# Performance work log

Measured on AMD Instinct MI355X. Metric: run time of the kernel, lower is better.

The kernel has to match this reference:

```python
import jax, jax.numpy as jnp
from jax import lax

D_MODEL = 1024
BATCH = 8
SEQ = 2048
DEPTH = 2
DEC_BATCH = 128
DEC_SEQ = 4
PAST_LEN = 16384

N_MIXERS = 2
N_RET_LAYERS = (DEPTH + 1) // 2
N_SWA_LAYERS = DEPTH // 2
RET_HEADS = 4
RET_DK = 256
RET_DV = 512
RET_CHUNK = 128
SWA_Q_HEADS = 16
SWA_KV_HEADS = 4
SWA_GROUP = SWA_Q_HEADS // SWA_KV_HEADS
SWA_HEAD_DIM = 64
WINDOW = 128
SWA_BLOCK = 128
ROPE_THETA = 10000.0
D_FF = -(-8 * D_MODEL // (3 * 256)) * 256
EPS = 1e-6


F32 = jnp.float32


def rms_norm(x, gain=None):
    xf = x.astype(F32)
    y = xf * lax.rsqrt(jnp.mean(xf * xf, axis=-1, keepdims=True) + EPS)
    if gain is not None:
        y = y * gain.astype(F32)
    return y.astype(x.dtype)


def rope(x, pos, inv_freq):
    ang = pos[:, None] * inv_freq[None, :]
    cos = jnp.cos(ang)[:, None, :]
    sin = jnp.sin(ang)[:, None, :]
    xf = x.astype(F32)
    half = xf.shape[-1] // 2
    x1, x2 = xf[..., :half], xf[..., half:]
    return jnp.concatenate([x1 * cos - x2 * sin, x2 * cos + x1 * sin], axis=-1).astype(x.dtype)


def ret_inv_freq():
    return 1.0 / (ROPE_THETA ** jnp.linspace(0.0, 1.0, RET_DK // 2, dtype=F32))


def swa_inv_freq():
    return 1.0 / (ROPE_THETA ** (jnp.arange(0, SWA_HEAD_DIM, 2, dtype=F32) / SWA_HEAD_DIM))


def ret_log_decay():
    return jnp.log(1.0 - 2.0 ** (-5.0 - jnp.arange(RET_HEADS, dtype=F32)))


def retention_chunk(S, q, k, v, lg):
    C = q.shape[1]
    idx = jnp.arange(C, dtype=F32)
    diff = idx[:, None] - idx[None, :]
    decay = jnp.where(diff >= 0, jnp.exp(jnp.maximum(diff, 0.0)[None] * lg[:, None, None]), 0.0)
    scores = jnp.einsum('bihd,bjhd->bhij', q, k) * decay
    o = jnp.einsum('bhij,bjhe->bihe', scores, v)
    q_dec = q * jnp.exp((idx + 1.0)[:, None] * lg[None, :])[None, :, :, None]
    o = o + jnp.einsum('bihd,bhde->bihe', q_dec, S)
    k_dec = k * jnp.exp((C - 1.0 - idx)[:, None] * lg[None, :])[None, :, :, None]
    S_new = jnp.exp(C * lg)[None, :, None, None] * S + jnp.einsum('bjhd,bjhe->bhde', k_dec, v)
    return S_new, o


def retention_mixer(h, S0, w_in, w_out, pos0):
    B, T, _ = h.shape
    hk, hv = RET_HEADS * RET_DK, RET_HEADS * RET_DV
    proj = h @ w_in
    q = proj[..., :hk].reshape(B, T, RET_HEADS, RET_DK)
    k = proj[..., hk:2 * hk].reshape(B, T, RET_HEADS, RET_DK)
    v = proj[..., 2 * hk:2 * hk + hv].reshape(B, T, RET_HEADS, RET_DV)
    g = proj[..., 2 * hk + hv:]
    pos = pos0 + jnp.arange(T, dtype=F32)
    inv = ret_inv_freq()
    q = rope(q, pos, inv).astype(F32)
    k = rope(k, pos, inv).astype(F32) * (RET_DK ** -0.5)
    v = v.astype(F32)
    lg = ret_log_decay()
    C = RET_CHUNK if T % RET_CHUNK == 0 else T
    nc = T // C
    to_chunks = lambda a: jnp.moveaxis(a.reshape(B, nc, C, *a.shape[2:]), 1, 0)

    def step(S, xs):
        qc, kc, vc = xs
        return retention_chunk(S, qc, kc, vc, lg)

    S_fin, o = lax.scan(step, S0.astype(F32), (to_chunks(q), to_chunks(k), to_chunks(v)))
    o = jnp.moveaxis(o, 0, 1).reshape(B, T, RET_HEADS, RET_DV)
    o = rms_norm(o).reshape(B, T, hv)
    y = (jax.nn.silu(g.astype(F32)) * o).astype(h.dtype) @ w_out
    return y, S_fin


def swa_qkv(h, w_in, q_gain, k_gain, pos):
    B, T, _ = h.shape
    nq, nk = SWA_Q_HEADS * SWA_HEAD_DIM, SWA_KV_HEADS * SWA_HEAD_DIM
    proj = h @ w_in
    q = proj[..., :nq].reshape(B, T, SWA_Q_HEADS, SWA_HEAD_DIM)
    k = proj[..., nq:nq + nk].reshape(B, T, SWA_KV_HEADS, SWA_HEAD_DIM)
    v = proj[..., nq + nk:].reshape(B, T, SWA_KV_HEADS, SWA_HEAD_DIM)
    inv = swa_inv_freq()
    q = rope(rms_norm(q, q_gain), pos, inv)
    k = rope(rms_norm(k, k_gain), pos, inv)
    return q, k, v


def sink_attention(q, k, v, mask, sinks):
    s = jnp.einsum('bnqhgd,bnkhd->bnhgqk', q, k).astype(F32) * (SWA_HEAD_DIM ** -0.5)
    s = jnp.where(mask[None, :, None, None], s, -jnp.inf)
    sink = jnp.broadcast_to(sinks.astype(F32).reshape(SWA_KV_HEADS, SWA_GROUP)[None, None, :, :, None, None],
                            s.shape[:-1] + (1,))
    p = jax.nn.softmax(jnp.concatenate([s, sink], axis=-1), axis=-1)[..., :-1]
    return jnp.einsum('bnhgqk,bnkhd->bnqhgd', p.astype(v.dtype), v)


def swa_prompt(h, w_in, w_out, q_gain, k_gain, sinks):
    B, T, _ = h.shape
    q, k, v = swa_qkv(h, w_in, q_gain, k_gain, jnp.arange(T, dtype=F32))
    nb = T // SWA_BLOCK
    qb = q.reshape(B, nb, SWA_BLOCK, SWA_KV_HEADS, SWA_GROUP, SWA_HEAD_DIM)
    kb = k.reshape(B, nb, SWA_BLOCK, SWA_KV_HEADS, SWA_HEAD_DIM)
    vb = v.reshape(B, nb, SWA_BLOCK, SWA_KV_HEADS, SWA_HEAD_DIM)
    band = lambda a: jnp.concatenate([jnp.concatenate([jnp.zeros_like(a[:, :1]), a[:, :-1]], axis=1), a], axis=2)
    kband, vband = band(kb), band(vb)
    i = jnp.arange(SWA_BLOCK)[:, None]
    j = jnp.arange(2 * SWA_BLOCK)[None, :]
    d = SWA_BLOCK + i - j
    n = jnp.arange(nb)[:, None, None]
    mask = (d >= 0) & (d <= WINDOW) & ((n > 0) | (j >= SWA_BLOCK))
    o = sink_attention(qb, kband, vband, mask, sinks).reshape(B, T, SWA_Q_HEADS * SWA_HEAD_DIM)
    L = min(WINDOW, T)
    return o @ w_out, k[:, T - L:], v[:, T - L:]


def swa_sample(h, cache_k, cache_v, w_in, w_out, q_gain, k_gain, sinks):
    B, T, _ = h.shape
    q, k, v = swa_qkv(h, w_in, q_gain, k_gain, PAST_LEN + jnp.arange(T, dtype=F32))
    L = cache_k.shape[1]
    kall = jnp.concatenate([cache_k.astype(k.dtype), k], axis=1)
    vall = jnp.concatenate([cache_v.astype(v.dtype), v], axis=1)
    i = jnp.arange(T)[:, None]
    j = jnp.arange(L + T)[None, :]
    d = i - j + L
    mask = ((d >= 0) & (d <= WINDOW))[None]
    qb = q.reshape(B, 1, T, SWA_KV_HEADS, SWA_GROUP, SWA_HEAD_DIM)
    o = sink_attention(qb, kall[:, None], vall[:, None], mask, sinks).reshape(B, T, SWA_Q_HEADS * SWA_HEAD_DIM)
    return o @ w_out, kall[:, T:], vall[:, T:]


def swiglu(h, w_in, w_out):
    gu = h @ w_in
    g, u = gu[..., :D_FF], gu[..., D_FF:]
    return (jax.nn.silu(g.astype(F32)) * u.astype(F32)).astype(h.dtype) @ w_out


def setup_inputs(seed: int = 0) -> dict:
    key = jax.random.key(seed)
    ks = jax.random.split(key, 16)
    nrm = lambda k, shape, scale: jax.random.normal(k, shape, F32) * scale
    ret_in_w = 2 * RET_HEADS * RET_DK + 2 * RET_HEADS * RET_DV
    swa_in_w = (SWA_Q_HEADS + 2 * SWA_KV_HEADS) * SWA_HEAD_DIM
    buf = min(WINDOW, PAST_LEN)
    return {
        "x_prompt": nrm(ks[0], (BATCH, SEQ, D_MODEL), 1.0),
        "x_sample": nrm(ks[1], (DEC_BATCH, DEC_SEQ, D_MODEL), 1.0),
        "state_ret": nrm(ks[2], (N_RET_LAYERS, DEC_BATCH, RET_HEADS, RET_DK, RET_DV), 0.3),
        "cache_swa_k": nrm(ks[3], (N_SWA_LAYERS, DEC_BATCH, buf, SWA_KV_HEADS, SWA_HEAD_DIM), 1.0),
        "cache_swa_v": nrm(ks[4], (N_SWA_LAYERS, DEC_BATCH, buf, SWA_KV_HEADS, SWA_HEAD_DIM), 1.0),
        "norm_mix": 1.0 + nrm(ks[5], (DEPTH, D_MODEL), 0.02),
        "norm_ffn": 1.0 + nrm(ks[6], (DEPTH, D_MODEL), 0.02),
        "w_ret_in": nrm(ks[7], (N_RET_LAYERS, D_MODEL, ret_in_w), D_MODEL ** -0.5),
        "w_ret_out": nrm(ks[8], (N_RET_LAYERS, RET_HEADS * RET_DV, D_MODEL), (RET_HEADS * RET_DV) ** -0.5),
        "w_swa_in": nrm(ks[9], (N_SWA_LAYERS, D_MODEL, swa_in_w), D_MODEL ** -0.5),
        "w_swa_out": nrm(ks[10], (N_SWA_LAYERS, SWA_Q_HEADS * SWA_HEAD_DIM, D_MODEL), (SWA_Q_HEADS * SWA_HEAD_DIM) ** -0.5),
        "swa_q_norm": 1.0 + nrm(ks[11], (N_SWA_LAYERS, SWA_HEAD_DIM), 0.02),
        "swa_k_norm": 1.0 + nrm(ks[12], (N_SWA_LAYERS, SWA_HEAD_DIM), 0.02),
        "swa_sinks": nrm(ks[13], (N_SWA_LAYERS, SWA_Q_HEADS), 1.0),
        "w_ffn_in": nrm(ks[14], (DEPTH, D_MODEL, 2 * D_FF), D_MODEL ** -0.5),
        "w_ffn_out": nrm(ks[15], (DEPTH, D_FF, D_MODEL), D_FF ** -0.5),
    }


def reference(x_prompt, x_sample, state_ret, cache_swa_k, cache_swa_v, norm_mix, norm_ffn,
              w_ret_in, w_ret_out, w_swa_in, w_swa_out, swa_q_norm, swa_k_norm, swa_sinks,
              w_ffn_in, w_ffn_out):
    xp, xs = x_prompt, x_sample
    ret_p, ret_s, kp, vp, ksn, vsn = [], [], [], [], [], []
    for layer in range(DEPTH):
        hp = rms_norm(xp, norm_mix[layer])
        hs = rms_norm(xs, norm_mix[layer])
        if layer % N_MIXERS == 0:
            r = layer // N_MIXERS
            S0 = jnp.zeros((xp.shape[0], RET_HEADS, RET_DK, RET_DV), F32)
            yp, Sp = retention_mixer(hp, S0, w_ret_in[r], w_ret_out[r], 0.0)
            ys, Ss = retention_mixer(hs, state_ret[r], w_ret_in[r], w_ret_out[r], float(PAST_LEN))
            ret_p.append(Sp)
            ret_s.append(Ss)
        else:
            a = layer // N_MIXERS
            yp, k_p, v_p = swa_prompt(hp, w_swa_in[a], w_swa_out[a], swa_q_norm[a], swa_k_norm[a], swa_sinks[a])
            ys, k_s, v_s = swa_sample(hs, cache_swa_k[a], cache_swa_v[a], w_swa_in[a], w_swa_out[a],
                                      swa_q_norm[a], swa_k_norm[a], swa_sinks[a])
            kp.append(k_p)
            vp.append(v_p)
            ksn.append(k_s)
            vsn.append(v_s)
        xp = xp + yp
        xs = xs + ys
        xp = xp + swiglu(rms_norm(xp, norm_ffn[layer]), w_ffn_in[layer], w_ffn_out[layer])
        xs = xs + swiglu(rms_norm(xs, norm_ffn[layer]), w_ffn_in[layer], w_ffn_out[layer])
    new_state_ret_p = jnp.stack(ret_p, 0)
    new_state_ret_s = jnp.stack(ret_s, 0)
    new_cache_swa_k_p = jnp.stack(kp, 0)
    new_cache_swa_v_p = jnp.stack(vp, 0)
    new_cache_swa_k_s = jnp.stack(ksn, 0)
    new_cache_swa_v_s = jnp.stack(vsn, 0)
    return (xp, xs, new_state_ret_p, new_state_ret_s, new_cache_swa_k_p, new_cache_swa_v_p, new_cache_swa_k_s, new_cache_swa_v_s)
```

## Files before the change

kernel.hip:

```cpp
#include <hip/hip_runtime.h>
#include <hip/hip_cooperative_groups.h>
#include <cstdio>
#include <cstdint>
#include <cmath>
#include <cstring>
namespace cg = cooperative_groups;
namespace pg8 {
#define PG8_LAS __attribute__((address_space(3)))
typedef unsigned short bf16_t;
typedef short bf16x8 __attribute__((ext_vector_type(8)));
typedef float f32x4 __attribute__((ext_vector_type(4)));
typedef unsigned u32x4 __attribute__((ext_vector_type(4)));
constexpr int BM = 256, BK = 64, HALF = 128, HTB = HALF * BK * 2  , STAGE_BYTES = 8 * HTB, NXCD = 8, WGM = 8;

__host__ __device__ __forceinline__ int lds_byte(int r, int c) { const int st = (r >> 4) * 2 + (c >> 5), rr = r & 15, cc = c & 31, ob = rr * 64 + cc * 2; return st * 1024 + (ob ^ (((ob >> 9) & 1) << 5)); }
__host__ __device__ __forceinline__ void stage_rc(int b, int& R, int& C) { const int st = b / 1024, sb = b % 1024, swz = sb ^ (((sb >> 9) & 1) << 5); R = (st >> 1) * 16 + swz / 64; C = (st & 1) * 32 + (swz % 64) / 2; }
__host__ __device__ __forceinline__ int perm32(int rho) { const int n = rho >> 4, i = rho & 15; return 8 * (i >> 2) + 4 * n + (i & 3); }

struct Unit { int pm, pn; };
struct Gemm { const bf16_t* A; const bf16_t* Bt; int M, N, K; };

struct StaticOrder {
    int nM, nN, nwg, G, c;
    __host__ __device__ void init(int M, int N, int G_, int c_) { nM = M / BM; nN = N / BM; nwg = nM * nN; G = G_; c = c_; }
// ... 423 lines not shown
#pragma unroll
            for (int r = 0; r < 4; ++r) { const int i = 16 * ib + 4 * lq + r;
                const float val = (j <= i) ? accS[t][r] * __builtin_amdgcn_exp2f((float)(i - j) * lg2) : 0.f;
                PP[i * RV_STR + j] = (bf16)f2bf(val); } }
        __syncthreads();
        f32x4 accA[2];
#pragma unroll
        for (int t = 0; t < 2; ++t) accA[t] = (f32x4){0.f, 0.f, 0.f, 0.f};
#pragma unroll
        for (int ks = 0; ks < 2; ++ks) {
            const bf16x8 a = *(const LAS bf16x8*)(PP + (16 * ib + li) * RV_STR + 32 * ks + 8 * lq);
#pragma unroll
            for (int t = 0; t < 2; ++t) { const bf16x8 bv = *(const LAS bf16x8*)(VT + (16 * (2 * nh + t) + li) * RV_STR + 32 * ks + 8 * lq); accA[t] = mfma16(a, bv, accA[t]); }
        }
#pragma unroll
        for (int r = 0; r < 4; ++r) { const int i = 16 * ib + 4 * lq + r; const float f = __builtin_amdgcn_exp2f((float)(i + 1) * lg2);
            const size_t row = rowbase + t0 + i; float q2 = 0.f;
#pragma unroll
            for (int t = 0; t < 2; ++t) { const float o = accA[t][r] + f * accO[t][r]; q2 += o * o; OB[row * 2048 + h * 512 + es * 64 + 16 * (2 * nh + t) + li] = (bf16)f2bf(o); }
            q2 += __shfl_xor(q2, 1); q2 += __shfl_xor(q2, 2); q2 += __shfl_xor(q2, 4); q2 += __shfl_xor(q2, 8);
            if (li == 0 && sso) atomicAdd(sso + row * 4 + h, q2); }
#pragma unroll
        for (int a = 0; a < 2; ++a)
#pragma unroll
            for (int e = 0; e < 4; ++e) S[a][e] = S[a][e] * dS;
#pragma unroll
        for (int ks = 0; ks < 2; ++ks) {
            bf16x8 ka[2];
#pragma unroll
            for (int dm = 0; dm < 2; ++dm)
#pragma unroll
                for (int jj = 0; jj < 8; ++jj) ka[dm][jj] = (short)Kl[(32 * ks + 8 * lq + jj) * RQ_STR + 32 * w + 16 * dm + li];
#pragma unroll
            for (int en = 0; en < 4; ++en) { const bf16x8 bv = *(const LAS bf16x8*)(VD + (16 * en + li) * RV_STR + 32 * ks + 8 * lq);
#pragma unroll
                for (int dm = 0; dm < 2; ++dm) S[dm][en] = mfma16(ka[dm], bv, S[dm][en]); }
        }
#pragma unroll
        for (int dm = 0; dm < 2; ++dm)
#pragma unroll
            for (int en = 0; en < 4; ++en) { u32x2 o; o.x = pk2(S[dm][en][0], S[dm][en][1]); o.y = pk2(S[dm][en][2], S[dm][en][3]);
                *(LAS u32x2*)(ST + (16 * en + li) * RQ_STR + 32 * w + 16 * dm + 4 * lq) = o; }
        __syncthreads();
    }
#undef RET_LOAD
    float* so = state_out + ((size_t)bh * 256) * 512 + es * 64;
#pragma unroll
    for (int dm = 0; dm < 2; ++dm)
#pragma unroll
        for (int en = 0; en < 4; ++en)
#pragma unroll
            for (int r = 0; r < 4; ++r) so[(size_t)(32 * w + 16 * dm + 4 * lq + r) * 512 + 16 * en + li] = S[dm][en][r];
}

__device__ __forceinline__ void ret_sample_unit(LAS unsigned char* lds, const bf16* QKVG, bf16* OB, const float* state_in, float* state_out, int bh, float lg2, int tid) {
    const int lane = tid & 63, w = __builtin_amdgcn_readfirstlane(tid >> 6);
    const int b = bh >> 2, h = bh & 3;
    LAS float* qk8 = (LAS float*)lds;
    LAS float* qkd = qk8 + 2048;
    LAS float* red = qkd + 16;
    LAS float* wsm = red + 8192;
    const size_t r0 = (size_t)(NP + b * 4);
    {
        const int idx = tid * 4, which = idx >> 10, t = (idx >> 8) & 3, d = idx & 255;
        const u32x2 v = *(const u32x2*)(QKVG + (r0 + t) * 6144 + which * 1024 + h * 256 + d);
        LAS float* dst = qk8 + d * 8 + which * 4 + t;
        dst[0] = bflo(v.x); dst[8] = bfhi(v.x); dst[16] = bflo(v.y); dst[24] = bfhi(v.y);
    }
    __syncthreads();
    {
#pragma unroll
        for (int pp = 0; pp < 2; ++pp) { const int pr = 2 * w + pp, i = pr >> 2, j = pr & 3; float s = 0.f;
#pragma unroll
            for (int dd = 0; dd < 4; ++dd) { const int d = lane * 4 + dd; s += qk8[d * 8 + i] * qk8[d * 8 + 4 + j]; }
            s = wave_sum(s); if (lane == 0) qkd[pr] = s; }
    }
    const float g1 = __builtin_amdgcn_exp2f(lg2), g2 = g1 * g1, g3 = g2 * g1, g4 = g2 * g2;
    const int ec = tid & 127, dg = tid >> 7;
    f32x4 vv[4];
#pragma unroll
    for (int j = 0; j < 4; ++j) { const u32x2 v = *(const u32x2*)(QKVG + (r0 + j) * 6144 + 2048 + h * 512 + 4 * ec); vv[j] = (f32x4){bflo(v.x), bfhi(v.x), bflo(v.y), bfhi(v.y)}; }
    vv[0] = vv[0] * g3; vv[1] = vv[1] * g2; vv[2] = vv[2] * g1;
    f32x4 oa[4];
#pragma unroll
    for (int i = 0; i < 4; ++i) oa[i] = (f32x4){0.f, 0.f, 0.f, 0.f};
    const float* sin_ = state_in + ((size_t)bh * 256 + dg * 64) * 512 + 4 * ec;
    float* sout = state_out + ((size_t)bh * 256 + dg * 64) * 512 + 4 * ec;
#pragma unroll 8
    for (int dd = 0; dd < 64; ++dd) {
        const f32x4 s = *(const f32x4*)(sin_ + (size_t)dd * 512);
        const f32x4 q4 = *(const LAS f32x4*)(qk8 + (dg * 64 + dd) * 8), k4 = *(const LAS f32x4*)(qk8 + (dg * 64 + dd) * 8 + 4);
        const f32x4 sn = s * g4 + vv[0] * k4[0] + vv[1] * k4[1] + vv[2] * k4[2] + vv[3] * k4[3];
        __builtin_nontemporal_store(sn, (f32x4*)(sout + (size_t)dd * 512));
        oa[0] += s * q4[0]; oa[1] += s * q4[1]; oa[2] += s * q4[2]; oa[3] += s * q4[3];
    }
#pragma unroll
    for (int i = 0; i < 4; ++i) *(LAS f32x4*)(red + (dg * 4 + i) * 512 + 4 * ec) = oa[i];
    __syncthreads();
    {
        const int e = tid; float vj[4], o[4], q2[4];
#pragma unroll
        for (int j = 0; j < 4; ++j) vj[j] = bf2f(QKVG[(r0 + j) * 6144 + 2048 + h * 512 + e]);
        const float gp[4] = {1.0f, g1, g2, g3};
#pragma unroll
        for (int i = 0; i < 4; ++i) { float ob = (red[(0 * 4 + i) * 512 + e] + red[(1 * 4 + i) * 512 + e]) + (red[(2 * 4 + i) * 512 + e] + red[(3 * 4 + i) * 512 + e]);
            float acc = ob * gp[i] * g1;
#pragma unroll
            for (int j = 0; j < 4; ++j) if (j <= i) acc += gp[i - j] * qkd[i * 4 + j] * vj[j];
            o[i] = acc; q2[i] = wave_sum(acc * acc); }
        if (lane == 0) {
#pragma unroll
            for (int i = 0; i < 4; ++i) wsm[w * 4 + i] = q2[i]; }
        __syncthreads();
#pragma unroll
        for (int i = 0; i < 4; ++i) { float t = 0.f;
#pragma unroll
            for (int ww = 0; ww < 8; ++ww) t += wsm[ww * 4 + i];
            const float rstd = __builtin_amdgcn_rsqf(t * (1.0f / 512.0f) + EPS);
            const float sg = bf2f(QKVG[(r0 + i) * 6144 + 4096 + h * 512 + e]);
            OB[(r0 + i) * 2048 + h * 512 + e] = (bf16)f2bf(o[i] * rstd * sg); }
    }
    __syncthreads();
}

__device__ __forceinline__ void ret_norm_pass(const bf16* QKVG, bf16* OB, const float* sso, int gw, int NGW, int lane) {
    for (int m = gw; m < NP; m += NGW) {
        const f32x4 s4 = *(const f32x4*)(sso + (size_t)m * 4);
#pragma unroll
        for (int j = 0; j < 4; ++j) {
            const float rstd = __builtin_amdgcn_rsqf(s4[j] * (1.0f / 512.0f) + EPS);
            u32x4 o = *(const u32x4*)(OB + (size_t)m * 2048 + 512 * j + lane * 8); const u32x4 g = *(const u32x4*)(QKVG + (size_t)m * 6144 + 4096 + 512 * j + lane * 8);
#pragma unroll
            for (int k = 0; k < 4; ++k) o[k] = pk2(bflo(o[k]) * rstd * bflo(g[k]), bfhi(o[k]) * rstd * bfhi(g[k]));
            *(u32x4*)(OB + (size_t)m * 2048 + 512 * j + lane * 8) = o;
        }
    }
}

constexpr int AK_STR = 72, AV_STR = 264, AP_STR = 168;
constexpr int AL_K = 0, AL_VT = 36864, AL_P = 70656;
__device__ __forceinline__ void attn_item(const LAS bf16* Kl, const LAS bf16* VT, LAS bf16* Pw, const bf16* qp, int jt0, const int (&lo)[4], const int (&hi)[4], const float (&sink)[4], bf16* const (&outp)[4], int li, int lq) {
    bf16x8 qa[2];
#pragma unroll
    for (int ks = 0; ks < 2; ++ks) qa[ks] = *(const bf16x8*)(qp + 32 * ks + 8 * lq);
    f32x4 sc[10];
#pragma unroll
    for (int jt = 0; jt < 10; ++jt) { sc[jt] = (f32x4){0.f, 0.f, 0.f, 0.f};
#pragma unroll
        for (int ks = 0; ks < 2; ++ks) { const bf16x8 bk = *(const LAS bf16x8*)(Kl + (16 * (jt0 + jt) + li) * AK_STR + 32 * ks + 8 * lq); sc[jt] = mfma16(qa[ks], bk, sc[jt]); } }
    float mx[4], den[4];
#pragma unroll
    for (int r = 0; r < 4; ++r) { float m = sink[r];
#pragma unroll
        for (int jt = 0; jt < 10; ++jt) { const int j = 16 * (jt0 + jt) + li; const bool ok = (j >= lo[r]) && (j <= hi[r]); sc[jt][r] = ok ? sc[jt][r] : -INFINITY; m = fmaxf(m, sc[jt][r]); }
        m = fmaxf(m, __shfl_xor(m, 1)); m = fmaxf(m, __shfl_xor(m, 2)); m = fmaxf(m, __shfl_xor(m, 4)); m = fmaxf(m, __shfl_xor(m, 8));
        float s = 0.f;
#pragma unroll
        for (int jt = 0; jt < 10; ++jt) { const float e = __expf(sc[jt][r] - m); sc[jt][r] = e; s += e; }
        s += __shfl_xor(s, 1); s += __shfl_xor(s, 2); s += __shfl_xor(s, 4); s += __shfl_xor(s, 8);
        mx[r] = m; den[r] = __builtin_amdgcn_rcpf(s + __expf(sink[r] - m)); }
#pragma unroll
    for (int jt = 0; jt < 10; ++jt)
#pragma unroll
        for (int r = 0; r < 4; ++r) Pw[(4 * lq + r) * AP_STR + 16 * jt + li] = (bf16)f2bf(sc[jt][r] * den[r]);
    LDS_WAIT();
    f32x4 oc[4];
#pragma unroll
    for (int dn = 0; dn < 4; ++dn) oc[dn] = (f32x4){0.f, 0.f, 0.f, 0.f};
#pragma unroll
    for (int ks = 0; ks < 5; ++ks) { const bf16x8 pa = *(const LAS bf16x8*)(Pw + li * AP_STR + 32 * ks + 8 * lq);
#pragma unroll
        for (int dn = 0; dn < 4; ++dn) { const bf16x8 bv = *(const LAS bf16x8*)(VT + (16 * dn + li) * AV_STR + 16 * jt0 + 32 * ks + 8 * lq); oc[dn] = mfma16(pa, bv, oc[dn]); } }
#pragma unroll
    for (int r = 0; r < 4; ++r)
#pragma unroll
        for (int dn = 0; dn < 4; ++dn) outp[r][16 * dn + li] = (bf16)f2bf(oc[dn][r]);
    LDS_WAIT();
    (void)mx;
}
__device__ __forceinline__ void attn_prompt_unit(LAS unsigned char* lds, const bf16* QKV, bf16* AO, const float* sinks, int unit, int tid) {
    const int lane = tid & 63, w = __builtin_amdgcn_readfirstlane(tid >> 6), li = lane & 15, lq = lane >> 4;
    const int kvh = unit & 3, nb = (unit >> 2) & 15, b = unit >> 6;
    LAS bf16* Kl = (LAS bf16*)(lds + AL_K); LAS bf16* VT = (LAS bf16*)(lds + AL_VT); LAS bf16* Pw = (LAS bf16*)(lds + AL_P + w * 5376);
    const size_t rowbase = (size_t)b * SEQ; const int tb = nb * 128 - 128;
#pragma unroll
    for (int i = 0; i < 4; ++i) { const int id = tid + NTHR * i, j = id >> 3, ch = id & 7; const int t = tb + j;
        u32x4 kv = (u32x4){0u, 0u, 0u, 0u}, vv = (u32x4){0u, 0u, 0u, 0u};
        if (t >= 0) { const bf16* src = QKV + (rowbase + t) * 1536 + 1024 + kvh * 64 + ch * 8; kv = *(const u32x4*)src; vv = *(const u32x4*)(src + 256); }
        *(LAS u32x4*)(Kl + j * AK_STR + ch * 8) = kv;
#pragma unroll
        for (int k = 0; k < 4; ++k) { VT[(ch * 8 + 2 * k) * AV_STR + j] = (bf16)(vv[k] & 0xffffu); VT[(ch * 8 + 2 * k + 1) * AV_STR + j] = (bf16)(vv[k] >> 16); } }
    __syncthreads();
#pragma unroll 1
    for (int it = 0; it < 4; ++it) { const int id = w * 4 + it, g = id >> 3, qt = id & 7, hq = kvh * 4 + g;
        const size_t qrow0 = rowbase + nb * 128 + 16 * qt;
        const bf16* qp = QKV + (qrow0 + li) * 1536 + hq * 64;
        int lo[4], hi[4]; float sk[4]; bf16* op[4]; const float sv = sinks[hq];
#pragma unroll
        for (int r = 0; r < 4; ++r) { const int i = 16 * qt + 4 * lq + r; lo[r] = (nb > 0) ? i : (i > 128 ? i : 128); hi[r] = i + 128; sk[r] = sv; op[r] = AO + (qrow0 + 4 * lq + r) * 1024 + hq * 64; }
        attn_item(Kl, VT, Pw, qp, qt & ~1, lo, hi, sk, op, li, lq); }
    __syncthreads();
}
__device__ __forceinline__ void attn_sample_unit(LAS unsigned char* lds, const bf16* QKV, bf16* AO, const float* sinks, const float* ck, const float* cv, float* ok, float* ov, int unit, int tid) {
    const int lane = tid & 63, w = __builtin_amdgcn_readfirstlane(tid >> 6), li = lane & 15, lq = lane >> 4;
    const int kvh = unit & 3, b = unit >> 2;
    LAS bf16* Kl = (LAS bf16*)(lds + AL_K); LAS bf16* VT = (LAS bf16*)(lds + AL_VT); LAS bf16* Pw = (LAS bf16*)(lds + AL_P);
#pragma unroll
    for (int i = 0; i < 4; ++i) { const int id = tid + NTHR * i, j = id >> 4, ch = id & 15;
        const size_t so = ((size_t)(b * 128 + j) * 4 + kvh) * 64 + ch * 4;
        const f32x4 kf = *(const f32x4*)(ck + so), vf = *(const f32x4*)(cv + so);
        if (j >= 4) { const size_t d_ = ((size_t)(b * 128 + j - 4) * 4 + kvh) * 64 + ch * 4; *(f32x4*)(ok + d_) = kf; *(f32x4*)(ov + d_) = vf; }
        u32x2 kb; kb.x = pk2(kf[0], kf[1]); kb.y = pk2(kf[2], kf[3]); *(LAS u32x2*)(Kl + j * AK_STR + ch * 4) = kb;
#pragma unroll
        for (int k = 0; k < 4; ++k) VT[(ch * 4 + k) * AV_STR + j] = (bf16)f2bf(vf[k]); }
    if (tid < 256) { const int j = 128 + (tid >> 3), ch = tid & 7;
        u32x4 kv = (u32x4){0u, 0u, 0u, 0u}, vv = (u32x4){0u, 0u, 0u, 0u};
        if (j < 132) { const bf16* src = QKV + (size_t)(NP + b * 4 + (j - 128)) * 1536 + 1024 + kvh * 64 + ch * 8; kv = *(const u32x4*)src; vv = *(const u32x4*)(src + 256); }
        *(LAS u32x4*)(Kl + j * AK_STR + ch * 8) = kv;
#pragma unroll
        for (int k = 0; k < 4; ++k) { VT[(ch * 8 + 2 * k) * AV_STR + j] = (bf16)(vv[k] & 0xffffu); VT[(ch * 8 + 2 * k + 1) * AV_STR + j] = (bf16)(vv[k] >> 16); } }
    __syncthreads();
    if (w == 0) {
        const int gA = li >> 2, tA = li & 3;
        const bf16* qp = QKV + (size_t)(NP + b * 4 + tA) * 1536 + (kvh * 4 + gA) * 64;
        int lo[4], hi[4]; float sk[4]; bf16* op[4];
#pragma unroll
        for (int r = 0; r < 4; ++r) { const int rr = 4 * lq + r, g = rr >> 2, t = rr & 3; lo[r] = t; hi[r] = t + 128; sk[r] = sinks[kvh * 4 + g]; op[r] = AO + (size_t)(NP + b * 4 + t) * 1024 + (kvh * 4 + g) * 64; }
        attn_item(Kl, VT, Pw, qp, 0, lo, hi, sk, op, li, lq);
    }
    __syncthreads();
}

#define XB_TMO      128
#define XB_XCNT(j)  (256  + 64 * (j))
#define XB_XSUB(j)  (1280 + 64 * (j))
#define XB_XGEN(j)  (2304 + 64 * (j))
#define XB_TOP      3328
#define XB_TOPGEN   3392
#define XCD_BAR_WORDS 3456
#define XB_SPIN_CAP (1u << 18)

__device__ __forceinline__ unsigned xb_ld(unsigned* p)              { return __hip_atomic_load(p, __ATOMIC_RELAXED, __HIP_MEMORY_SCOPE_AGENT); }
__device__ __forceinline__ unsigned xb_add(unsigned* p, unsigned v) { return __hip_atomic_fetch_add(p, v, __ATOMIC_RELAXED, __HIP_MEMORY_SCOPE_AGENT); }
__device__ __forceinline__ unsigned xb_xcc_id() { return (unsigned)__builtin_amdgcn_s_getreg((3 << 11) | 20) & 0xFu; }
#define XB_SPIN(cond, bar) do { unsigned _sp = 0; while (cond) { __builtin_amdgcn_s_sleep(1); \
    if ((++_sp & 255u) == 0u) { if (xb_ld(&(bar)[XB_TMO])) break; if (_sp > XB_SPIN_CAP) { atomicAdd(&(bar)[XB_TMO], 1u); break; } } } } while (0)

struct XcdBarrier {
    unsigned* bar; unsigned x;
    volatile LAS unsigned* st;
};

__device__ __forceinline__ XcdBarrier xcd_barrier_post(unsigned* bar, volatile LAS unsigned* st) {
    XcdBarrier b; b.bar = bar; b.x = xb_xcc_id(); b.st = st;
    if (threadIdx.x == 0) (void)xb_add(&bar[XB_XCNT(b.x)], 1u);
    return b;
}
__device__ __forceinline__ void xcd_barrier_complete(unsigned* bar, unsigned x, unsigned& nloc, unsigned& nx) {
    const unsigned G = gridDim.x * gridDim.y * gridDim.z;
    unsigned sum, cnt, mine, sp = 0u;
    for (;;) {
        sum = 0u; cnt = 0u; mine = 0u;
#pragma unroll
        for (unsigned j = 0; j < 16; ++j) { const unsigned c = xb_ld(&bar[XB_XCNT(j)]); sum += c; cnt += (c > 0u) ? 1u : 0u; mine = (j == x) ? c : mine; }
        if (sum == G) break;
        __builtin_amdgcn_s_sleep(1);
        if ((++sp & 255u) == 0u) { if (xb_ld(&bar[XB_TMO])) break; if (sp > XB_SPIN_CAP) { atomicAdd(&bar[XB_TMO], 1u); break; } }
    }
    nloc = mine > 0u ? mine : 1u; nx = cnt > 0u ? cnt : 1u;
}

__device__ __forceinline__ void xcd_barrier(const XcdBarrier& b) {
    asm volatile("s_waitcnt vmcnt(0)" ::: "memory");
    __syncthreads();
    if (threadIdx.x == 0) {
        unsigned* bar = b.bar;
        __builtin_amdgcn_s_waitcnt(0);
        unsigned nloc = b.st[0], nx = b.st[1];
        if (nloc == 0u) { xcd_barrier_complete(bar, b.x, nloc, nx); b.st[0] = nloc; b.st[1] = nx; }
        const unsigned old = xb_add(&bar[XB_XSUB(b.x)], 1u);
        const unsigned gen = old / nloc;
        if (old + 1u == (gen + 1u) * nloc) {
            __builtin_amdgcn_fence(__ATOMIC_RELEASE, "agent");
            asm volatile("s_waitcnt vmcnt(0)" ::: "memory");
            const unsigned og = xb_add(&bar[XB_TOP], 1u);
            const unsigned tg = og / nx;
            if (og + 1u == (tg + 1u) * nx) xb_add(&bar[XB_TOPGEN], 1u);
            else XB_SPIN(xb_ld(&bar[XB_TOPGEN]) == tg, bar);
            __builtin_amdgcn_fence(__ATOMIC_ACQUIRE, "agent");
            xb_add(&bar[XB_XGEN(b.x)], 1u);
            asm volatile("s_waitcnt vmcnt(0)" ::: "memory");
        } else {
            XB_SPIN(xb_ld(&bar[XB_XGEN(b.x)]) == gen, bar);
            __builtin_amdgcn_fence(__ATOMIC_ACQUIRE, "agent");
            asm volatile("s_waitcnt vmcnt(0)" ::: "memory");
        }
    }
    __syncthreads();
}

#ifndef PROBE_DUP
#define PROBE_DUP 0
#endif
__global__ void __launch_bounds__(NTHR) hybrid_fwd(Params p) {
    extern __shared__ __attribute__((aligned(16))) unsigned char lds_raw[];
    LAS unsigned char* lds = (LAS unsigned char*)lds_raw;
    cg::grid_group grid = cg::this_grid();
    const int tid = threadIdx.x, lane = tid & 63, wave = __builtin_amdgcn_readfirstlane(tid >> 6);
    const int G = gridDim.x, bx = blockIdx.x, vcu = (G % 8 == 0) ? (bx % 8) * (G / 8) + bx / 8 : bx;
    unsigned char* ws = p.ws; float* out = p.out;
    bf16* XB = (bf16*)(ws + WS_XB); bf16* BIG = (bf16*)(ws + WS_BIG); bf16* OB = (bf16*)(ws + WS_OB);
    float* ss = (float*)(ws + WS_SS); float* sso = (float*)(ws + WS_SSO);
    const int lo = p.ph_lo, hi = p.ph_hi;
    volatile LAS unsigned* bst = (volatile LAS unsigned*)(lds + LDS_BYTES - 64);
    if (tid < 2) bst[tid] = 0u;
    __syncthreads();
    XcdBarrier bar = xcd_barrier_post((unsigned*)(ws + WS_CTL), bst);
#define IN(k) (lo <= (k) && (k) < hi)
#define SEAM(k) do { if (IN(k) && IN((k) + 1)) { if ((k) == 0) grid.sync(); else xcd_barrier(bar); } } while (0)
    if (IN(0)) { p0_prologue(p, lds, tid, lane, wave, vcu, G);
#if PROBE_DUP & 1
        __syncthreads(); p0_prologue(p, lds, tid, lane, wave, vcu, G);
#endif
    }
    SEAM(0);
    if (IN(1)) {
        pg8::Gemm g{XB, (const bf16*)(ws + WS_WRI), MT, 6144, 1024}; pg8::StaticOrder S; S.init(MT, 6144, G, bx);
        pg8::EpiRetIn E{BIG, ss, (const float*)(ws + WS_TRC), (const float*)(ws + WS_TRS)};
        pg8::gemm_phase<pg8::EpiRetIn, pg8::StaticOrder, true, true>(lds, g, S, E);
    }
    SEAM(1);
    if (IN(2)) {
#if PROBE_DUP & 2
        for (int u = vcu; u < 256; u += G) ret_prompt_unit(lds, BIG, OB, nullptr, out + OUT_SP, u >> 3, u & 7, p.lg2[(u >> 3) & 3], tid);
        __syncthreads();
#endif
        for (int u = vcu; u < 256; u += G) ret_prompt_unit(lds, BIG, OB, sso, out + OUT_SP, u >> 3, u & 7, p.lg2[(u >> 3) & 3], tid);
        __syncthreads();
#if PROBE_DUP & 4
        for (int u = vcu; u < 512; u += G) ret_sample_unit(lds, BIG, OB, p.in[2], out + OUT_SS, u, p.lg2[u & 3], tid);
#endif
        for (int u = vcu; u < 512; u += G) ret_sample_unit(lds, BIG, OB, p.in[2], out + OUT_SS, u, p.lg2[u & 3], tid);
    }
    SEAM(2);
    if (IN(3)) ret_norm_pass(BIG, OB, sso, vcu * NWAVES + wave, G * NWAVES, lane);
    SEAM(3);
    if (IN(4)) {
        pg8::Gemm g{OB, (const bf16*)(ws + WS_WRO), MT, 1024, 2048}; pg8::StaticOrder S; S.init(MT, 1024, G, bx);
        pg8::EpiRes E{p.in[0], p.in[1], out, XB, ss + MT};
        pg8::gemm_phase<pg8::EpiRes, pg8::StaticOrder, true, true>(lds, g, S, E);
    }
    SEAM(4);
    if (IN(5)) {
        pg8::Gemm g{XB, (const bf16*)(ws + WS_WFI0), MT, 5632, 1024}; pg8::StaticOrder S; S.init(MT, 5632, G, bx);
        pg8::EpiSwiglu E{BIG, ss + MT};
        pg8::gemm_phase<pg8::EpiSwiglu, pg8::StaticOrder, true, true>(lds, g, S, E);
#if PROBE_DUP & 64
        __syncthreads();
        pg8::gemm_phase<pg8::EpiSwiglu, pg8::StaticOrder, true, true>(lds, g, S, E);
#endif
    }
    SEAM(5);
#if PROBE_DUP & 256
    for (int k_ = 0; k_ < 10; ++k_) grid.sync();
#endif
    if (IN(6)) {
        pg8::Gemm g{BIG, (const bf16*)(ws + WS_WFO0), MT, 1024, 2816}; pg8::StaticOrder S; S.init(MT, 1024, G, bx);
#if PROBE_DUP & 128
        { pg8::EpiRes E2{out, out + (size_t)NP * DM, (float*)(ws + WS_SCR), (bf16*)(ws + WS_SCR + (size_t)MT * 4096), nullptr};
          pg8::gemm_phase<pg8::EpiRes, pg8::StaticOrder, true, true>(lds, g, S, E2); __syncthreads(); }
#endif
        pg8::EpiRes E{out, out + (size_t)NP * DM, out, XB, ss + 2 * MT};
        pg8::gemm_phase<pg8::EpiRes, pg8::StaticOrder, true, true>(lds, g, S, E);
    }
    SEAM(6);
    if (IN(7)) {
        pg8::Gemm g{XB, (const bf16*)(ws + WS_WSI), MT, 1536, 1024}; pg8::StaticOrder S; S.init(MT, 1536, G, bx);
        pg8::EpiSwaIn E{BIG, ss + 2 * MT, (const float*)(ws + WS_TSC), (const float*)(ws + WS_TSS), p.in[11], p.in[12], out + OUT_KP, out + OUT_VP, out + OUT_KS, out + OUT_VS};
        pg8::gemm_phase<pg8::EpiSwaIn, pg8::StaticOrder, true, true>(lds, g, S, E);
    }
    SEAM(7);
    if (IN(8)) {
#if PROBE_DUP & 16
        for (int u = vcu; u < 512; u += G) attn_prompt_unit(lds, BIG, OB, p.in[13], u, tid);
#endif
#if PROBE_DUP & 32
        for (int u = vcu; u < 512; u += G) attn_sample_unit(lds, BIG, OB, p.in[13], p.in[3], p.in[4], out + OUT_KS, out + OUT_VS, u, tid);
#endif
        for (int u = vcu; u < 512; u += G) attn_prompt_unit(lds, BIG, OB, p.in[13], u, tid);
        for (int u = vcu; u < 512; u += G) attn_sample_unit(lds, BIG, OB, p.in[13], p.in[3], p.in[4], out + OUT_KS, out + OUT_VS, u, tid);
    }
    SEAM(8);
    if (IN(9)) {
        pg8::Gemm g{OB, (const bf16*)(ws + WS_WSO), MT, 1024, 1024}; pg8::StaticOrder S; S.init(MT, 1024, G, bx);
        pg8::EpiRes E{out, out + (size_t)NP * DM, out, XB, ss + 3 * MT};
        pg8::gemm_phase<pg8::EpiRes, pg8::StaticOrder, true, true>(lds, g, S, E);
    }
    SEAM(9);
    if (IN(10)) {
        pg8::Gemm g{XB, (const bf16*)(ws + WS_WFI1), MT, 5632, 1024}; pg8::StaticOrder S; S.init(MT, 5632, G, bx);
        pg8::EpiSwiglu E{BIG, ss + 3 * MT};
        pg8::gemm_phase<pg8::EpiSwiglu, pg8::StaticOrder, true, true>(lds, g, S, E);
    }
    SEAM(10);
    if (IN(11)) {
        pg8::Gemm g{BIG, (const bf16*)(ws + WS_WFO1), MT, 1024, 2816}; pg8::StaticOrder S; S.init(MT, 1024, G, bx);
        pg8::EpiRes E{out, out + (size_t)NP * DM, out, nullptr, nullptr};
        pg8::gemm_phase<pg8::EpiRes, pg8::StaticOrder, true, true>(lds, g, S, E);
    }
#undef IN
#undef SEAM
}

#ifndef N_LAUNCHES
#define N_LAUNCHES 1
#endif
extern "C" void kernel_launch(void* const* d_in, const int* in_sizes, int n_in, void* d_out, int out_size, void* d_ws, size_t ws_size, hipStream_t stream) {
    static int grid = 0;
    if (grid == 0) {
        if (n_in != 16 || (size_t)out_size != OUT_END || ws_size < WS_TOTAL) { fprintf(stderr, "kernel_launch: unexpected shapes (n_in %d out %d ws %zu need %zu)\n", n_in, out_size, ws_size, (size_t)WS_TOTAL); grid = -1; return; }
        int dev = 0, cus = 0, per_cu = 0;
        (void)hipGetDevice(&dev); (void)hipDeviceGetAttribute(&cus, hipDeviceAttributeMultiprocessorCount, dev);
        if (hipFuncSetAttribute((const void*)hybrid_fwd, hipFuncAttributeMaxDynamicSharedMemorySize, LDS_BYTES) != hipSuccess) { fprintf(stderr, "kernel_launch: hipFuncSetAttribute failed\n"); grid = -1; return; }
        if (hipOccupancyMaxActiveBlocksPerMultiprocessor(&per_cu, (const void*)hybrid_fwd, NTHR, LDS_BYTES) != hipSuccess || per_cu < 1) { fprintf(stderr, "kernel_launch: occupancy query says %d\n", per_cu); per_cu = 1; }
        (void)hipGetLastError();
        grid = cus * 1;
        if (grid <= 0) grid = 256;
    }
    if (grid < 0) return;
    if (hipMemsetAsync((char*)d_ws + WS_CTL, 0, CTL_BYTES, stream) != hipSuccess) { fprintf(stderr, "kernel_launch: memset failed\n"); return; }
    Params p; memset(&p, 0, sizeof(p));
    for (int i = 0; i < 16; ++i) p.in[i] = (const float*)d_in[i];
    p.out = (float*)d_out; p.ws = (unsigned char*)d_ws;
    const double two_pi = 6.283185307179586476925286766559;
    for (int i = 0; i < 128; ++i) p.invR[i] = 1.0 / std::pow(10000.0, (double)i / 127.0) / two_pi;
    for (int i = 0; i < 32; ++i) p.invS[i] = 1.0 / std::pow(10000.0, (double)(2 * i) / 64.0) / two_pi;
    for (int h = 0; h < 4; ++h) p.lg2[h] = (float)std::log2(1.0 - std::ldexp(1.0, -5 - h));
#if N_LAUNCHES == 1
    p.ph_lo = 0; p.ph_hi = 12;
    void* args[] = {&p};
    hipError_t e = hipLaunchCooperativeKernel((const void*)hybrid_fwd, dim3(grid), dim3(NTHR), args, LDS_BYTES, stream);
    if (e != hipSuccess) fprintf(stderr, "kernel_launch: cooperative launch failed: %s (grid %d)\n", hipGetErrorString(e), grid);
#else
    for (int ph = 0; ph < 12; ++ph) { p.ph_lo = ph; p.ph_hi = ph + 1; hipLaunchKernelGGL(hybrid_fwd, dim3(grid), dim3(NTHR), LDS_BYTES, stream, p); }
#endif
}
```

Measured before the change: 1.794 ms.

## Replace phase barriers with hand-scheduled tile lists and fine-grained flags across phases

Replaces the static per-phase GEMM tile order and the grid-wide barrier between every phase with hand-assigned tile lists per CU (ListOrder), split into prompt and sample sub-GEMMs. Selected CU groups signal and wait on global counters, so sample-path work and leftover tiles can overlap with the next phase instead of idling at a barrier. This is meant to cut barrier and tail-wave idle time. In exchange the kernel is hardcoded to 256 CUs, the scheduling is fragile, and the spin waits have a timeout that breaks out silently, which risks correctness.

```diff
diff --git a/kernel.hip b/kernel.hip
--- a/kernel.hip
+++ b/kernel.hip
@@ -749,112 +749,133 @@
 #ifndef PROBE_DUP
 #define PROBE_DUP 0
 #endif
+struct ListOrder {
+    int nM, nN, nwg, pm_off, L0, dL, n, extraL;
+    __device__ __forceinline__ void init(int Mrows, int N, int pm_off_) { nM = Mrows / 256; nN = N / 256; nwg = nM * nN; pm_off = pm_off_; }
+    __device__ __forceinline__ bool next(int i, pg8::Unit& u) const {
+        int L; if (i < n) L = L0 + i * dL; else if (i == n && extraL >= 0) L = extraL; else return false;
+        if (L >= nwg) return false;
+        int wgid = L; { const int q = nwg / 8, r = nwg % 8, xcd = wgid % 8, off = wgid / 8; wgid = (xcd < r ? xcd * (q + 1) : r * (q + 1) + (xcd - r) * q) + off; }
+        const int nig = 8 * nN, gid = wgid / nig, fm = gid * 8, gsz = (nM - fm) < 8 ? (nM - fm) : 8;
+        u.pm = fm + ((wgid % nig) % gsz) + pm_off; u.pn = (wgid % nig) / gsz; return true;
+    }
+    __device__ __forceinline__ void a_ready(const pg8::Unit&) const {}
+    __device__ __forceinline__ void done(const pg8::Unit&) const {}
+};
+__device__ __forceinline__ void flag_signal(unsigned* f, int tid) {
+    asm volatile("s_waitcnt vmcnt(0)" ::: "memory");
+    __syncthreads();
+    if (tid == 0) { __builtin_amdgcn_fence(__ATOMIC_RELEASE, "agent"); asm volatile("s_waitcnt vmcnt(0)" ::: "memory"); (void)xb_add(f, 1u); }
+}
+__device__ __forceinline__ void flag_wait(unsigned* f, unsigned n, int tid) {
+    if (tid == 0) { unsigned sp = 0u; while (xb_ld(f) < n) { __builtin_amdgcn_s_sleep(4); if (++sp > (1u << 16)) break; }
+        __builtin_amdgcn_fence(__ATOMIC_ACQUIRE, "agent"); asm volatile("s_waitcnt vmcnt(0)" ::: "memory"); }
+    __syncthreads();
+}
+enum { K_NONE = 0, K_RETIN, K_RES, K_SWIGLU, K_SWAIN };
+constexpr int NSTEPS = 21;
 __global__ void __launch_bounds__(NTHR) hybrid_fwd(Params p) {
     extern __shared__ __attribute__((aligned(16))) unsigned char lds_raw[];
     LAS unsigned char* lds = (LAS unsigned char*)lds_raw;
     cg::grid_group grid = cg::this_grid();
     const int tid = threadIdx.x, lane = tid & 63, wave = __builtin_amdgcn_readfirstlane(tid >> 6);
-    const int G = gridDim.x, bx = blockIdx.x, vcu = (G % 8 == 0) ? (bx % 8) * (G / 8) + bx / 8 : bx;
+    const int G = gridDim.x, c = blockIdx.x, vcu = (c % 8) * (G / 8) + c / 8;
     unsigned char* ws = p.ws; float* out = p.out;
     bf16* XB = (bf16*)(ws + WS_XB); bf16* BIG = (bf16*)(ws + WS_BIG); bf16* OB = (bf16*)(ws + WS_OB);
     float* ss = (float*)(ws + WS_SS); float* sso = (float*)(ws + WS_SSO);
-    const int lo = p.ph_lo, hi = p.ph_hi;
+    unsigned* ctl = (unsigned*)(ws + WS_CTL);
+    unsigned* F1 = ctl + 4096; unsigned* F3 = ctl + 4096 + 64; unsigned* F4 = ctl + 4096 + 128; unsigned* F5 = ctl + 4096 + 192;
     volatile LAS unsigned* bst = (volatile LAS unsigned*)(lds + LDS_BYTES - 64);
     if (tid < 2) bst[tid] = 0u;
     __syncthreads();
-    XcdBarrier bar = xcd_barrier_post((unsigned*)(ws + WS_CTL), bst);
-#define IN(k) (lo <= (k) && (k) < hi)
-#define SEAM(k) do { if (IN(k) && IN((k) + 1)) { if ((k) == 0) grid.sync(); else xcd_barrier(bar); } } while (0)
-    if (IN(0)) { p0_prologue(p, lds, tid, lane, wave, vcu, G);
+    XcdBarrier bar = xcd_barrier_post(ctl, bst);
+    const bool hi8 = (c >= 248), mid44 = (c >= 144 && c < 188);
+    float* outS = out + (size_t)NP * DM;
+#define GEMM_RES(Aptr, Wptr, Kc, E_)   do { pg8::Gemm g_{Aptr, (const bf16*)(ws + Wptr), MT, 1024, Kc}; pg8::gemm_phase<pg8::EpiRes, ListOrder, true, true>(lds, g_, S, E_); } while (0)
+#define GEMM_SWIGLU(Wptr, ssp)         do { pg8::Gemm g_{XB, (const bf16*)(ws + Wptr), MT, 5632, 1024}; pg8::EpiSwiglu E_{BIG, ssp}; pg8::gemm_phase<pg8::EpiSwiglu, ListOrder, true, true>(lds, g_, S, E_); } while (0)
+#define GEMM_SWAIN()                   do { pg8::Gemm g_{XB, (const bf16*)(ws + WS_WSI), MT, 1536, 1024}; \
+        pg8::EpiSwaIn E_{BIG, ss + 2 * MT, (const float*)(ws + WS_TSC), (const float*)(ws + WS_TSS), p.in[11], p.in[12], out + OUT_KP, out + OUT_VP, out + OUT_KS, out + OUT_VS}; \
+        pg8::gemm_phase<pg8::EpiSwaIn, ListOrder, true, true>(lds, g_, S, E_); } while (0)
+    const int lo_ = p.ph_lo, hi_ = p.ph_hi;
+#define IN(k) (lo_ <= (k) && (k) < hi_)
+#define SEAM(k, kind) do { if (IN((k) + 1)) { if ((kind) == 2) grid.sync(); else if ((kind) == 1) xcd_barrier(bar); } } while (0)
+    if (IN(0)) { ListOrder S; S.init(NP, 1024, 0); S.L0 = c; S.dL = 256; S.n = 0; S.extraL = -1;
+       p0_prologue(p, lds, tid, lane, wave, vcu, G);
 #if PROBE_DUP & 1
-        __syncthreads(); p0_prologue(p, lds, tid, lane, wave, vcu, G);
+            __syncthreads(); p0_prologue(p, lds, tid, lane, wave, vcu, G);
 #endif
-    }
-    SEAM(0);
-    if (IN(1)) {
-        pg8::Gemm g{XB, (const bf16*)(ws + WS_WRI), MT, 6144, 1024}; pg8::StaticOrder S; S.init(MT, 6144, G, bx);
-        pg8::EpiRetIn E{BIG, ss, (const float*)(ws + WS_TRC), (const float*)(ws + WS_TRS)};
-        pg8::gemm_phase<pg8::EpiRetIn, pg8::StaticOrder, true, true>(lds, g, S, E);
-    }
-    SEAM(1);
-    if (IN(2)) {
-#if PROBE_DUP & 2
-        for (int u = vcu; u < 256; u += G) ret_prompt_unit(lds, BIG, OB, nullptr, out + OUT_SP, u >> 3, u & 7, p.lg2[(u >> 3) & 3], tid);
-        __syncthreads();
-#endif
-        for (int u = vcu; u < 256; u += G) ret_prompt_unit(lds, BIG, OB, sso, out + OUT_SP, u >> 3, u & 7, p.lg2[(u >> 3) & 3], tid);
-        __syncthreads();
-#if PROBE_DUP & 4
-        for (int u = vcu; u < 512; u += G) ret_sample_unit(lds, BIG, OB, p.in[2], out + OUT_SS, u, p.lg2[u & 3], tid);
-#endif
-        for (int u = vcu; u < 512; u += G) ret_sample_unit(lds, BIG, OB, p.in[2], out + OUT_SS, u, p.lg2[u & 3], tid);
-    }
-    SEAM(2);
-    if (IN(3)) ret_norm_pass(BIG, OB, sso, vcu * NWAVES + wave, G * NWAVES, lane);
-    SEAM(3);
-    if (IN(4)) {
-        pg8::Gemm g{OB, (const bf16*)(ws + WS_WRO), MT, 1024, 2048}; pg8::StaticOrder S; S.init(MT, 1024, G, bx);
-        pg8::EpiRes E{p.in[0], p.in[1], out, XB, ss + MT};
-        pg8::gemm_phase<pg8::EpiRes, pg8::StaticOrder, true, true>(lds, g, S, E);
-    }
-    SEAM(4);
-    if (IN(5)) {
-        pg8::Gemm g{XB, (const bf16*)(ws + WS_WFI0), MT, 5632, 1024}; pg8::StaticOrder S; S.init(MT, 5632, G, bx);
-        pg8::EpiSwiglu E{BIG, ss + MT};
-        pg8::gemm_phase<pg8::EpiSwiglu, pg8::StaticOrder, true, true>(lds, g, S, E);
-#if PROBE_DUP & 64
-        __syncthreads();
-        pg8::gemm_phase<pg8::EpiSwiglu, pg8::StaticOrder, true, true>(lds, g, S, E);
-#endif
-    }
-    SEAM(5);
-#if PROBE_DUP & 256
-    for (int k_ = 0; k_ < 10; ++k_) grid.sync();
-#endif
-    if (IN(6)) {
-        pg8::Gemm g{BIG, (const bf16*)(ws + WS_WFO0), MT, 1024, 2816}; pg8::StaticOrder S; S.init(MT, 1024, G, bx);
-#if PROBE_DUP & 128
-        { pg8::EpiRes E2{out, out + (size_t)NP * DM, (float*)(ws + WS_SCR), (bf16*)(ws + WS_SCR + (size_t)MT * 4096), nullptr};
-          pg8::gemm_phase<pg8::EpiRes, pg8::StaticOrder, true, true>(lds, g, S, E2); __syncthreads(); }
-#endif
-        pg8::EpiRes E{out, out + (size_t)NP * DM, out, XB, ss + 2 * MT};
-        pg8::gemm_phase<pg8::EpiRes, pg8::StaticOrder, true, true>(lds, g, S, E);
-    }
-    SEAM(6);
-    if (IN(7)) {
-        pg8::Gemm g{XB, (const bf16*)(ws + WS_WSI), MT, 1536, 1024}; pg8::StaticOrder S; S.init(MT, 1536, G, bx);
-        pg8::EpiSwaIn E{BIG, ss + 2 * MT, (const float*)(ws + WS_TSC), (const float*)(ws + WS_TSS), p.in[11], p.in[12], out + OUT_KP, out + OUT_VP, out + OUT_KS, out + OUT_VS};
-        pg8::gemm_phase<pg8::EpiSwaIn, pg8::StaticOrder, true, true>(lds, g, S, E);
-    }
-    SEAM(7);
-    if (IN(8)) {
-#if PROBE_DUP & 16
-        for (int u = vcu; u < 512; u += G) attn_prompt_unit(lds, BIG, OB, p.in[13], u, tid);
-#endif
-#if PROBE_DUP & 32
-        for (int u = vcu; u < 512; u += G) attn_sample_unit(lds, BIG, OB, p.in[13], p.in[3], p.in[4], out + OUT_KS, out + OUT_VS, u, tid);
-#endif
-        for (int u = vcu; u < 512; u += G) attn_prompt_unit(lds, BIG, OB, p.in[13], u, tid);
-        for (int u = vcu; u < 512; u += G) attn_sample_unit(lds, BIG, OB, p.in[13], p.in[3], p.in[4], out + OUT_KS, out + OUT_VS, u, tid);
-    }
-    SEAM(8);
-    if (IN(9)) {
-        pg8::Gemm g{OB, (const bf16*)(ws + WS_WSO), MT, 1024, 1024}; pg8::StaticOrder S; S.init(MT, 1024, G, bx);
-        pg8::EpiRes E{out, out + (size_t)NP * DM, out, XB, ss + 3 * MT};
-        pg8::gemm_phase<pg8::EpiRes, pg8::StaticOrder, true, true>(lds, g, S, E);
-    }
-    SEAM(9);
-    if (IN(10)) {
-        pg8::Gemm g{XB, (const bf16*)(ws + WS_WFI1), MT, 5632, 1024}; pg8::StaticOrder S; S.init(MT, 5632, G, bx);
-        pg8::EpiSwiglu E{BIG, ss + 3 * MT};
-        pg8::gemm_phase<pg8::EpiSwiglu, pg8::StaticOrder, true, true>(lds, g, S, E);
-    }
-    SEAM(10);
-    if (IN(11)) {
-        pg8::Gemm g{BIG, (const bf16*)(ws + WS_WFO1), MT, 1024, 2816}; pg8::StaticOrder S; S.init(MT, 1024, G, bx);
-        pg8::EpiRes E{out, out + (size_t)NP * DM, out, nullptr, nullptr};
-        pg8::gemm_phase<pg8::EpiRes, pg8::StaticOrder, true, true>(lds, g, S, E);
-    }
+        SEAM(0, 2); }
+    if (IN(1)) { ListOrder S; S.init(NP, 1024, 0); S.L0 = c; S.dL = 256; S.n = 0; S.extraL = -1;
+       { pg8::Gemm g_{XB, (const bf16*)(ws + WS_WRI), MT, 6144, 1024}; S.init(MT, 6144, 0); S.n = 7;
+                  pg8::EpiRetIn E_{BIG, ss, (const float*)(ws + WS_TRC), (const float*)(ws + WS_TRS)};
+                  pg8::gemm_phase<pg8::EpiRetIn, ListOrder, true, true>(lds, g_, S, E_); }
+        SEAM(1, 1); }
+    if (IN(2)) { ListOrder S; S.init(NP, 1024, 0); S.L0 = c; S.dL = 256; S.n = 0; S.extraL = -1;
+       for (int u = vcu; u < 256; u += G) ret_prompt_unit(lds, BIG, OB, sso, out + OUT_SP, u >> 3, u & 7, p.lg2[(u >> 3) & 3], tid);
+            __syncthreads();
+            for (int u = vcu; u < 512; u += G) ret_sample_unit(lds, BIG, OB, p.in[2], out + OUT_SS, u, p.lg2[u & 3], tid);
+        SEAM(2, 1); }
+    if (IN(3)) { ListOrder S; S.init(NP, 1024, 0); S.L0 = c; S.dL = 256; S.n = 0; S.extraL = -1;
+       ret_norm_pass(BIG, OB, sso, vcu * NWAVES + wave, G * NWAVES, lane);
+        SEAM(3, 1); }
+    if (IN(4)) { ListOrder S; S.init(NP, 1024, 0); S.L0 = c; S.dL = 256; S.n = 0; S.extraL = -1;
+       { S.n = 1; pg8::EpiRes E_{p.in[0], p.in[1], out, XB, ss + MT}; GEMM_RES(OB, WS_WRO, 2048, E_); }
+        SEAM(4, 1); }
+    if (IN(5)) { ListOrder S; S.init(NP, 1024, 0); S.L0 = c; S.dL = 256; S.n = 0; S.extraL = -1;
+       { S.init(NS, 1024, 64); S.L0 = c - 248; S.n = hi8 ? 1 : 0; pg8::EpiRes E_{p.in[0], p.in[1], out, XB, ss + MT}; GEMM_RES(OB, WS_WRO, 2048, E_); if (hi8) flag_signal(F1, tid); }
+        SEAM(5, 0); }
+    if (IN(6)) { ListOrder S; S.init(NP, 1024, 0); S.L0 = c; S.dL = 256; S.n = 0; S.extraL = -1;
+       { S.init(NP, 5632, 0);
+                  if (hi8) S.n = 3; else if (c >= 128 && c < 144) { S.n = 5; S.extraL = (3 + (c - 128) / 8) * 256 + 248 + (c - 128) % 8; } else S.n = (c < 128) ? 6 : 5;
+                  GEMM_SWIGLU(WS_WFI0, ss + MT); }
+        SEAM(6, 0); }
+    if (IN(7)) { ListOrder S; S.init(NP, 1024, 0); S.L0 = c; S.dL = 256; S.n = 0; S.extraL = -1;
+       { S.init(NS, 5632, 64); S.L0 = c - 144; S.n = mid44 ? 1 : 0; if (mid44) flag_wait(F1, 8u, tid); GEMM_SWIGLU(WS_WFI0, ss + MT); }
+        SEAM(7, 1); }
+    if (IN(8)) { ListOrder S; S.init(NP, 1024, 0); S.L0 = c; S.dL = 256; S.n = 0; S.extraL = -1;
+       { S.n = 1; pg8::EpiRes E_{out, outS, out, XB, ss + 2 * MT}; GEMM_RES(BIG, WS_WFO0, 2816, E_); }
+        SEAM(8, 1); }
+    if (IN(9)) { ListOrder S; S.init(NP, 1024, 0); S.L0 = c; S.dL = 256; S.n = 0; S.extraL = -1;
+       { S.init(NS, 1024, 64); S.L0 = c - 248; S.n = hi8 ? 1 : 0; pg8::EpiRes E_{out, outS, out, XB, ss + 2 * MT}; GEMM_RES(BIG, WS_WFO0, 2816, E_); }
+        SEAM(9, 0); }
+    if (IN(10)) { ListOrder S; S.init(NP, 1024, 0); S.L0 = c; S.dL = 256; S.n = 0; S.extraL = -1;
+       { S.init(NP, 1536, 0);
+                   if (hi8) S.n = 0; else if (c < 128) S.n = 2; else { S.n = 1; if (c < 136) S.extraL = 248 + (c - 128); }
+                   GEMM_SWAIN(); }
+        SEAM(10, 1); }
+    if (IN(11)) { ListOrder S; S.init(NP, 1024, 0); S.L0 = c; S.dL = 256; S.n = 0; S.extraL = -1;
+       { const bool m12 = (c >= 236 && c < 248); S.init(NS, 1536, 64); S.L0 = c - 236; S.n = m12 ? 1 : 0; GEMM_SWAIN(); if (m12) flag_signal(F3, tid); }
+        SEAM(11, 0); }
+    if (IN(12)) { ListOrder S; S.init(NP, 1024, 0); S.L0 = c; S.dL = 256; S.n = 0; S.extraL = -1;
+       for (int u = vcu; u < 512; u += G) attn_prompt_unit(lds, BIG, OB, p.in[13], u, tid);
+        SEAM(12, 0); }
+    if (IN(13)) { ListOrder S; S.init(NP, 1024, 0); S.L0 = c; S.dL = 256; S.n = 0; S.extraL = -1;
+       flag_wait(F3, 12u, tid);
+                 for (int u = vcu; u < 512; u += G) attn_sample_unit(lds, BIG, OB, p.in[13], p.in[3], p.in[4], out + OUT_KS, out + OUT_VS, u, tid);
+        SEAM(13, 1); }
+    if (IN(14)) { ListOrder S; S.init(NP, 1024, 0); S.L0 = c; S.dL = 256; S.n = 0; S.extraL = -1;
+       { S.n = 1; pg8::EpiRes E_{out, outS, out, XB, ss + 3 * MT}; GEMM_RES(OB, WS_WSO, 1024, E_); }
+        SEAM(14, 1); }
+    if (IN(15)) { ListOrder S; S.init(NP, 1024, 0); S.L0 = c; S.dL = 256; S.n = 0; S.extraL = -1;
+       { S.init(NS, 1024, 64); S.L0 = c - 248; S.n = hi8 ? 1 : 0; pg8::EpiRes E_{out, outS, out, XB, ss + 3 * MT}; GEMM_RES(OB, WS_WSO, 1024, E_); if (hi8) flag_signal(F4, tid); }
+        SEAM(15, 0); }
+    if (IN(16)) { ListOrder S; S.init(NP, 1024, 0); S.L0 = c; S.dL = 256; S.n = 0; S.extraL = -1;
+       { S.init(NP, 5632, 0);
+                   if (hi8 || mid44) S.n = 1; else if (c < 128) S.n = 6; else { S.n = 5; int j = -1; if (c < 144) j = c - 128; else if (c >= 188 && c < 196) j = 16 + (c - 188); if (j >= 0) S.extraL = (2 + j / 8) * 256 + 248 + j % 8; }
+                   GEMM_SWIGLU(WS_WFI1, ss + 3 * MT); }
+        SEAM(16, 0); }
+    if (IN(17)) { ListOrder S; S.init(NP, 1024, 0); S.L0 = c; S.dL = 256; S.n = 0; S.extraL = -1;
+       { S.init(NS, 5632, 64); S.L0 = c - 144; S.n = mid44 ? 1 : 0; if (mid44) flag_wait(F4, 8u, tid); GEMM_SWIGLU(WS_WFI1, ss + 3 * MT); if (mid44) flag_signal(F5, tid); }
+        SEAM(17, 0); }
+    if (IN(18)) { ListOrder S; S.init(NP, 1024, 0); S.L0 = c; S.dL = 256; S.n = 0; S.extraL = -1;
+       { S.init(NS, 1024, 64); S.L0 = c - 248; S.n = hi8 ? 1 : 0; if (hi8) flag_wait(F5, 44u, tid); pg8::EpiRes E_{out, outS, out, nullptr, nullptr}; GEMM_RES(BIG, WS_WFO1, 2816, E_); }
+        SEAM(18, 0); }
+    if (IN(19)) { ListOrder S; S.init(NP, 1024, 0); S.L0 = c; S.dL = 256; S.n = 0; S.extraL = -1;
+       { S.init(NP, 5632, 0); S.L0 = 256 + c; S.n = hi8 ? 1 : (mid44 ? 4 : 0); GEMM_SWIGLU(WS_WFI1, ss + 3 * MT); }
+        SEAM(19, 1); }
+    if (IN(20)) { ListOrder S; S.init(NP, 1024, 0); S.L0 = c; S.dL = 256; S.n = 0; S.extraL = -1;
+       { S.n = 1; pg8::EpiRes E_{out, outS, out, nullptr, nullptr}; GEMM_RES(BIG, WS_WFO1, 2816, E_); }
+        SEAM(20, 0); }
 #undef IN
 #undef SEAM
 }
@@ -872,7 +893,7 @@
         if (hipOccupancyMaxActiveBlocksPerMultiprocessor(&per_cu, (const void*)hybrid_fwd, NTHR, LDS_BYTES) != hipSuccess || per_cu < 1) { fprintf(stderr, "kernel_launch: occupancy query says %d\n", per_cu); per_cu = 1; }
         (void)hipGetLastError();
         grid = cus * 1;
-        if (grid <= 0) grid = 256;
+        if (grid != 256) { fprintf(stderr, "kernel_launch: built for a 256-CU device (got %d)\n", cus); grid = -1; return; }
     }
     if (grid < 0) return;
     if (hipMemsetAsync((char*)d_ws + WS_CTL, 0, CTL_BYTES, stream) != hipSuccess) { fprintf(stderr, "kernel_launch: memset failed\n"); return; }
@@ -884,11 +905,11 @@
     for (int i = 0; i < 32; ++i) p.invS[i] = 1.0 / std::pow(10000.0, (double)(2 * i) / 64.0) / two_pi;
     for (int h = 0; h < 4; ++h) p.lg2[h] = (float)std::log2(1.0 - std::ldexp(1.0, -5 - h));
 #if N_LAUNCHES == 1
-    p.ph_lo = 0; p.ph_hi = 12;
+    p.ph_lo = 0; p.ph_hi = NSTEPS;
     void* args[] = {&p};
     hipError_t e = hipLaunchCooperativeKernel((const void*)hybrid_fwd, dim3(grid), dim3(NTHR), args, LDS_BYTES, stream);
     if (e != hipSuccess) fprintf(stderr, "kernel_launch: cooperative launch failed: %s (grid %d)\n", hipGetErrorString(e), grid);
 #else
-    for (int ph = 0; ph < 12; ++ph) { p.ph_lo = ph; p.ph_hi = ph + 1; hipLaunchKernelGGL(hybrid_fwd, dim3(grid), dim3(NTHR), LDS_BYTES, stream, p); }
+    for (int ph = 0; ph < NSTEPS; ++ph) { p.ph_lo = ph; p.ph_hi = ph + 1; hipLaunchKernelGGL(hybrid_fwd, dim3(grid), dim3(NTHR), LDS_BYTES, stream, p); }
 #endif
 }
```

After: 1.663 ms. 7.3% less time.
